# Kernel tuning notes

Hardware: AMD Instinct MI355X
Metric: run time of the kernel (lower is better)

Reference implementation:

```python
"""Hybrid diffusion / flow-matching backbone layer over latent tokens with a context prefix.

Inputs:
  x      (BATCH, SEQ, D_MODEL)      noisy latent tokens (flattened GRID_W-wide grid)
  c      (BATCH, D_MODEL)           per-sample conditioning vector
  ctx    (BATCH, CTX_LEN, D_MODEL)  context token sequence (un-noised prefix)
  c_ctx  (D_MODEL,)                 learned constant modulation vector for context tokens
  + per-layer weights (leading DEPTH axis) and the final RMSNorm gain.
Output:
  (BATCH, SEQ, D_MODEL) latent stream after DEPTH layers and a final RMSNorm.

Each layer: RMSNorm + adaLN modulation -> ONE combined input projection whose columns are
partitioned between (A) a short gated depthwise-conv mixer and (B) bidirectional multi-scale
retention (chunkwise-recurrent form, 2D rotary on latent q/k); each branch has a SiLU gate
path, its own projection to D_MODEL, the two branches are merged by per-channel sigmoid gates
computed from the input, then one output projection and an adaLN-gated residual add.
"""
import jax, jax.numpy as jnp
from jax import lax
import numpy as np

D_MODEL = 1024
BATCH = 4
SEQ = 4096
DEPTH = 1

CTX_LEN = 256
GRID_W = 64
CONV_WIDTH = D_MODEL
CONV_K = 3
RET_HEADS = 8
RET_DV = D_MODEL // RET_HEADS
RET_DK = RET_DV // 2
RET_QK_WIDTH = RET_HEADS * RET_DK
RET_V_WIDTH = RET_HEADS * RET_DV
CHUNK = 128
ROPE_BASE = 10000.0
EPS = 1e-6
IN_WIDTHS = (CONV_WIDTH, CONV_WIDTH, CONV_WIDTH, CONV_WIDTH,
             RET_QK_WIDTH, RET_QK_WIDTH, RET_V_WIDTH, RET_V_WIDTH, D_MODEL, D_MODEL)
SPLIT_POINTS = tuple(int(s) for s in np.cumsum(IN_WIDTHS)[:-1])
IN_WIDTH = int(sum(IN_WIDTHS))


def rmsnorm(x, w):
    x32 = x.astype(jnp.float32)
    y = x32 * lax.rsqrt(jnp.mean(x32 * x32, axis=-1, keepdims=True) + EPS)
    return (y * w.astype(jnp.float32)).astype(x.dtype)


def dwconv_centred(u, w, b):
    L = u.shape[1]
    pad = CONV_K // 2
    up = jnp.pad(u, ((0, 0), (pad, pad), (0, 0)))
    return sum(up[:, j:j + L] * w[j] for j in range(CONV_K)) + b


def to_heads(t, d):
    B_, L, _ = t.shape
    return t.reshape(B_, L, RET_HEADS, d).transpose(0, 2, 1, 3)


def rope2d(t):
    L = t.shape[2]
    rows = L // GRID_W
    row = jnp.repeat(jnp.arange(rows), GRID_W).astype(jnp.float32)
    col = jnp.tile(jnp.arange(GRID_W), rows).astype(jnp.float32)
    nf = RET_DK // 4
    inv = ROPE_BASE ** (-jnp.arange(nf, dtype=jnp.float32) / nf)
    ang = jnp.concatenate([row[:, None] * inv, col[:, None] * inv], axis=-1)
    cos = jnp.cos(ang).astype(t.dtype)
    sin = jnp.sin(ang).astype(t.dtype)
    half = RET_DK // 2
    t1, t2 = t[..., :half], t[..., half:]
    return jnp.concatenate([t1 * cos - t2 * sin, t1 * sin + t2 * cos], axis=-1)


def retention_scan(q, k, v, log_gamma, s0):
    """Chunkwise-recurrent retention, one direction.
    o_n = sum_{m<=n} gamma^{n-m} (q_n . k_m) v_m + gamma^{n+1} q_n S0.
    q, k: (B, H, L, dk); v: (B, H, L, dv); log_gamma: (H,); s0: (B, H, dk, dv)."""
    B_, H, L, dk = q.shape
    dv = v.shape[-1]
    n = L // CHUNK
    qc = q.astype(jnp.float32).reshape(B_, H, n, CHUNK, dk)
    kc = k.astype(jnp.float32).reshape(B_, H, n, CHUNK, dk)
    vc = v.astype(jnp.float32).reshape(B_, H, n, CHUNK, dv)
    idx = jnp.arange(CHUNK, dtype=jnp.float32)
    diff = idx[:, None] - idx[None, :]
    dmask = jnp.where(diff >= 0, jnp.exp(log_gamma[:, None, None] * jnp.maximum(diff, 0.0)), 0.0)
    scores = jnp.einsum('bhnid,bhnjd->bhnij', qc, kc) * dmask[None, :, None]
    inner = jnp.einsum('bhnij,bhnjv->bhniv', scores, vc)
    k_dec = jnp.exp(log_gamma[:, None] * (CHUNK - 1 - idx))
    kv = jnp.einsum('bhnjd,hj,bhnjv->bhndv', kc, k_dec, vc)
    chunk_decay = jnp.exp(log_gamma * CHUNK)[None, :, None, None]

    def step(s, kv_c):
        return chunk_decay * s + kv_c, s

    _, s_prev = lax.scan(step, s0.astype(jnp.float32), jnp.moveaxis(kv, 2, 0))
    s_prev = jnp.moveaxis(s_prev, 0, 2)
    q_dec = jnp.exp(log_gamma[:, None] * (idx + 1.0))
    cross = jnp.einsum('bhnid,hi,bhndv->bhniv', qc, q_dec, s_prev)
    return (inner + cross).reshape(B_, H, L, dv)


def bidir_retention(q, k, v, lg_f, lg_b, s0_f, s0_b):
    o_f = retention_scan(q, k, v, lg_f, s0_f)
    flip = lambda t: t[:, :, ::-1]
    o_b = retention_scan(flip(q), flip(k), flip(v), lg_b, s0_b)
    return o_f + flip(o_b)


def ctx_final_states(k, v, lg_f, lg_b):
    Lc = k.shape[2]
    m = jnp.arange(Lc, dtype=jnp.float32)
    k32 = k.astype(jnp.float32)
    v32 = v.astype(jnp.float32)
    dec_f = jnp.exp(lg_f[:, None] * (Lc - 1 - m))
    dec_b = jnp.exp(lg_b[:, None] * m)
    s_f = jnp.einsum('bhmd,hm,bhmv->bhdv', k32, dec_f, v32)
    s_b = jnp.einsum('bhmd,hm,bhmv->bhdv', k32, dec_b, v32)
    return s_f, s_b


def retention_groupnorm(ret, gn_w, dtype):
    mu = jnp.mean(ret, axis=-1, keepdims=True)
    var = jnp.mean(jnp.square(ret - mu), axis=-1, keepdims=True)
    rn = (ret - mu) * lax.rsqrt(var + EPS)
    B_, H, L, dv = rn.shape
    rn = rn.transpose(0, 2, 1, 3).reshape(B_, L, H * dv)
    return (rn * gn_w.astype(jnp.float32)).astype(dtype)


def split_heads(proj, rotary):
    h, bg, cg, za, q, k, v, zb, ga, gb = jnp.split(proj, SPLIT_POINTS, axis=-1)
    q = to_heads(q, RET_DK)
    k = to_heads(k, RET_DK) * (RET_DK ** -0.5)
    v = to_heads(v, RET_DV)
    if rotary:
        q, k = rope2d(q), rope2d(k)
    return (h, bg, cg, za, zb, ga, gb), (q, k, v)


def merge_branches(parts, ret, conv_w, conv_b, gn_w, w_a, w_b, w_out):
    h, bg, cg, za, zb, ga, gb = parts
    conv_out = dwconv_centred(cg * h, conv_w, conv_b)
    y_a = (jax.nn.silu(za) * bg * conv_out) @ w_a
    ret_n = retention_groupnorm(ret, gn_w, h.dtype)
    y_b = (jax.nn.silu(zb) * ret_n) @ w_b
    return (jax.nn.sigmoid(ga) * y_a + jax.nn.sigmoid(gb) * y_b) @ w_out


def setup_inputs(seed: int = 0) -> dict:
    key = jax.random.key(seed)
    ks = jax.random.split(key, 20)
    f32 = jnp.float32
    nrm = lambda k, shape, s: jax.random.normal(k, shape, f32) * s
    base_gamma = 1.0 - 2.0 ** (-5.0 - np.arange(RET_HEADS, dtype=np.float32))
    base_logit = jnp.asarray(np.log(base_gamma / (1.0 - base_gamma)), f32)
    decay_logit = base_logit[None, None, :] + nrm(ks[10], (DEPTH, 2, RET_HEADS), 0.1)
    return {
        "x": nrm(ks[0], (BATCH, SEQ, D_MODEL), 1.0),
        "c": nrm(ks[1], (BATCH, D_MODEL), 1.0),
        "ctx": nrm(ks[2], (BATCH, CTX_LEN, D_MODEL), 1.0),
        "c_ctx": nrm(ks[3], (D_MODEL,), 1.0),
        "norm_w": 1.0 + nrm(ks[4], (DEPTH, D_MODEL), 0.02),
        "ada_w": nrm(ks[5], (DEPTH, D_MODEL, 3 * D_MODEL), 0.5 * D_MODEL ** -0.5),
        "ada_b": nrm(ks[6], (DEPTH, 3 * D_MODEL), 0.02),
        "w_in": nrm(ks[7], (DEPTH, D_MODEL, IN_WIDTH), D_MODEL ** -0.5),
        "conv_w": nrm(ks[8], (DEPTH, CONV_K, CONV_WIDTH), CONV_K ** -0.5),
        "conv_b": nrm(ks[9], (DEPTH, CONV_WIDTH), 0.02),
        "decay_logit": decay_logit,
        "gn_w": 1.0 + nrm(ks[11], (DEPTH, RET_V_WIDTH), 0.02),
        "w_a": nrm(ks[12], (DEPTH, CONV_WIDTH, D_MODEL), CONV_WIDTH ** -0.5),
        "w_b": nrm(ks[13], (DEPTH, RET_V_WIDTH, D_MODEL), RET_V_WIDTH ** -0.5),
        "w_out": nrm(ks[14], (DEPTH, D_MODEL, D_MODEL), D_MODEL ** -0.5),
        "final_norm_w": 1.0 + nrm(ks[15], (D_MODEL,), 0.02),
    }


def reference(x, c, ctx, c_ctx, norm_w, ada_w, ada_b, w_in, conv_w, conv_b,
              decay_logit, gn_w, w_a, w_b, w_out, final_norm_w):
    for l in range(DEPTH):
        mod_x = jax.nn.silu(c) @ ada_w[l] + ada_b[l]
        sh_x, sc_x, g_x = jnp.split(mod_x[:, None, :], 3, axis=-1)
        mod_c = jax.nn.silu(c_ctx) @ ada_w[l] + ada_b[l]
        sh_c, sc_c, g_c = jnp.split(mod_c, 3, axis=-1)
        xm = rmsnorm(x, norm_w[l]) * (1.0 + sc_x) + sh_x
        cm = rmsnorm(ctx, norm_w[l]) * (1.0 + sc_c) + sh_c
        parts_x, (qx, kx, vx) = split_heads(xm @ w_in[l], rotary=True)
        parts_c, (qc, kc, vc) = split_heads(cm @ w_in[l], rotary=False)
        lg = jax.nn.log_sigmoid(decay_logit[l].astype(jnp.float32))
        s_f, s_b = ctx_final_states(kc, vc, lg[0], lg[1])
        ret_x = bidir_retention(qx, kx, vx, lg[0], lg[1], s_f, s_b)
        y_x = merge_branches(parts_x, ret_x, conv_w[l], conv_b[l], gn_w[l], w_a[l], w_b[l], w_out[l])
        if l < DEPTH - 1:
            zeros = jnp.zeros_like(s_f)
            ret_c = bidir_retention(qc, kc, vc, lg[0], lg[1], zeros, zeros)
            y_c = merge_branches(parts_c, ret_c, conv_w[l], conv_b[l], gn_w[l], w_a[l], w_b[l], w_out[l])
            ctx = ctx + g_c * y_c
        x = x + g_x * y_x
    return rmsnorm(x, final_norm_w)
```

## Files before the change

### kernel.hip

```cpp
#include <hip/hip_runtime.h>
#include <cstdio>
#include <cstdint>

#ifndef MK_LAUNCH_PER_PHASE
#define MK_LAUNCH_PER_PHASE 0
#endif
#ifndef MK_NAIVE_MASK
#define MK_NAIVE_MASK 0x00u
#endif

#ifndef MK_REP_MASK
#define MK_REP_MASK 0u
#endif
#ifndef MK_PHASES
#define MK_PHASES 0x1ff
#endif
#ifndef MK_NAIVE_AVAIL
#define MK_NAIVE_AVAIL 0xffu
#endif
#define DI __device__ __forceinline__
#define LAS __attribute__((address_space(3)))
typedef unsigned short bf16_t;
typedef float f32x4 __attribute__((ext_vector_type(4)));
typedef float f32x2 __attribute__((ext_vector_type(2)));
typedef unsigned u32x4 __attribute__((ext_vector_type(4)));
typedef unsigned u32x2 __attribute__((ext_vector_type(2)));
typedef short bf16x8 __attribute__((ext_vector_type(8)));
typedef short s16x4 __attribute__((ext_vector_type(4)));
typedef short v4i16_t __attribute__((ext_vector_type(4)));

constexpr int NB = 4, SEQ = 4096, DM = 1024, MTOK = NB * SEQ, CTXL = 256, MCTX = NB * CTXL, MALL = MTOK + MCTX;
constexpr int NIN = 9216, NH = 8, DK = 64, DV = 128, CHK = 128, NCHK = SEQ / CHK;
constexpr float EPS = 1e-6f;
constexpr size_t MiB = 1u << 20;
constexpr size_t WS_MOD = 0;
constexpr size_t WS_ROPE = 65536;
constexpr size_t WS_WA = 2 * MiB, WS_WB = 4 * MiB, WS_WOUT = 6 * MiB, WS_WIN = 8 * MiB;
constexpr size_t WS_XM = 26 * MiB;
constexpr size_t WS_KV = 8 * MiB;
constexpr size_t WS_KVC = 40 * MiB;
constexpr size_t WS_RET = 8 * MiB;
constexpr size_t WS_HC = 60 * MiB;
constexpr size_t WS_ST = 60 * MiB;
constexpr size_t WS_MM = 60 * MiB;
constexpr size_t WS_P = 92 * MiB;
constexpr size_t WS_Q = 124 * MiB, WS_K = 140 * MiB, WS_V = 156 * MiB, WS_SZB = 188 * MiB;
constexpr size_t WS_KC = 220 * MiB, WS_VC = 221 * MiB;
constexpr size_t WS_UB = 223 * MiB;
constexpr size_t WS_END = 255 * MiB;
constexpr int LDS_BYTES = 147456;
constexpr int LDS_MISC = 139264;
constexpr size_t WS_BAR = 131072, WS_BAR_BYTES = 16384;

DI float bf2f(bf16_t v) { return __uint_as_float((unsigned)v << 16); }
DI float bflo(unsigned w) { return __uint_as_float(w << 16); }
DI float bfhi(unsigned w) { return __uint_as_float(w & 0xffff0000u); }
typedef __bf16 bf16x2_t __attribute__((ext_vector_type(2)));
DI unsigned cvt_pk_bf16(float lo, float hi) { const f32x2 f = {lo, hi}; const bf16x2_t v = __builtin_convertvector(f, bf16x2_t); return __builtin_bit_cast(unsigned, v); }
DI bf16_t f2bf(float f) { return (bf16_t)(cvt_pk_bf16(f, 0.f) & 0xffffu); }
DI float wave_sum(float v) {
#pragma unroll
    for (int o = 1; o < 64; o <<= 1) v += __shfl_xor(v, o);
    return v;
}
struct Tid { int tid, lane, wave; };
DI Tid opaque_tid() { int t = threadIdx.x; asm volatile("" : "+v"(t)); Tid r; r.tid = t; r.lane = t & 63; r.wave = __builtin_amdgcn_readfirstlane(t >> 6); return r; }
DI float siluf(float x) { return x * __builtin_amdgcn_rcpf(1.f + __expf(-x)); }
DI float log2_gamma(const float* decay_logit, int dir, int h) {
    const float x = decay_logit[dir * NH + h];
    const float ls = fminf(x, 0.f) - log1pf(expf(-fabsf(x)));
    return ls * 1.4426950408889634f;
}

namespace pg8 {
constexpr int BM = 256, BK = 64, HALF = 128, HTB = HALF * BK * 2, STAGE_BYTES = 8 * HTB, NXCD = 8, WGM = 8;
DI int lds_byte(int r, int c) { const int st = (r >> 4) * 2 + (c >> 5), rr = r & 15, cc = c & 31, ob = rr * 64 + cc * 2; return st * 1024 + (ob ^ (((ob >> 9) & 1) << 5)); }
DI void stage_rc(int b, int& R, int& C) { const int st = b / 1024, sb = b % 1024, swz = sb ^ (((sb >> 9) & 1) << 5); R = (st >> 1) * 16 + swz / 64; C = (st & 1) * 32 + (swz % 64) / 2; }
DI int perm32(int rho) { const int n = rho >> 4, i = rho & 15; return 8 * (i >> 2) + 4 * n + (i & 3); }
struct Unit { int pm, pn; };
DI void tile_of(int L, int nM, int nN, Unit& u) {
    const int nwg = nM * nN; int wgid = L;
    { const int q = nwg / NXCD, r = nwg % NXCD, xcd = wgid % NXCD, off = wgid / NXCD; wgid = (xcd < r ? xcd * (q + 1) : r * (q + 1) + (xcd - r) * q) + off; }
    const int nig = WGM * nN, gid = wgid / nig, fm = gid * WGM, gsz = (nM - fm) < WGM ? (nM - fm) : WGM;
    u.pm = fm + ((wgid % nig) % gsz); u.pn = (wgid % nig) / gsz;
}
template <int NSEG, class Epi, class Sched>
DI void gemm_phase(LAS unsigned char* lds, const char* const (&Ab)[2], const char* const (&Bb)[2], const Sched& S, const Epi& E) {
    constexpr int K = 1024, NTS = K / BK;
    constexpr int nt = NSEG * NTS;
    const Tid T = opaque_tid();
    const int tid = T.tid, wid = T.wave, lane = T.lane, wr = wid >> 2, wc = wid & 3, fr = lane & 15, fq = lane >> 4;
    unsigned voffA[2], voffB[2];
#pragma unroll
    for (int i = 0; i < 2; ++i) { int R, C; stage_rc(tid * 16 + i * 8192, R, C); const int Rb = (R & ~31) + perm32(R & 31);
        voffA[i] = (unsigned)(R * K + C) * 2u; voffB[i] = (unsigned)(Rb * K + C) * 2u; }
    constexpr size_t kstep = (size_t)(BK * 2);
    constexpr size_t hstep = (size_t)HALF * K * 2;
    constexpr size_t tstep = 2 * hstep;
    const unsigned ldsw = (unsigned)wid * 1024u;
    const int aoff = lds_byte(wr * 64 + fr, fq * 8), boff = lds_byte(wc * 32 + fr, fq * 8);
#define PG8_SA(b, h) (((b) * 2 + (h)) * HTB)
#define PG8_SB(b, h) ((4 + (b) * 2 + (h)) * HTB)
#define PG8_STAGE(bufoff, gbase, voff) do { _Pragma("unroll") for (int _i = 0; _i < 2; ++_i) \
        __builtin_amdgcn_global_load_lds((const unsigned*)((const char*)(gbase) + (voff)[_i]), (LAS unsigned*)(lds + (bufoff) + ldsw + _i * 8192), 16, 0, 0); } while (0)
#define PG8_LDA(dst, b, h) do { _Pragma("unroll") for (int m = 0; m < 4; ++m) _Pragma("unroll") for (int k = 0; k < 2; ++k) dst[m][k] = *(const LAS bf16x8*)(lds + PG8_SA(b, h) + aoff + m * 2048 + k * 1024); } while (0)
#define PG8_LDB(dst, b, h) do { _Pragma("unroll") for (int n = 0; n < 2; ++n) _Pragma("unroll") for (int k = 0; k < 2; ++k) dst[n][k] = *(const LAS bf16x8*)(lds + PG8_SB(b, h) + boff + n * 2048 + k * 1024); } while (0)
#define PG8_MMA(ai, bj, At, Bt) do { __builtin_amdgcn_s_setprio(1); _Pragma("unroll") for (int m = 0; m < 4; ++m) _Pragma("unroll") for (int n = 0; n < 2; ++n) _Pragma("unroll") for (int k = 0; k < 2; ++k) \
        acc[ai][bj][m][n] = __builtin_amdgcn_mfma_f32_16x16x32_bf16(Bt[n][k], At[m][k], acc[ai][bj][m][n], 0, 0, 0); __builtin_amdgcn_s_setprio(0); } while (0)
#define PG8_WAIT_V(n) asm volatile("s_waitcnt vmcnt(" #n ")" ::: "memory")
#define PG8_WAIT_L(n) asm volatile("s_waitcnt lgkmcnt(" #n ")" ::: "memory")
#define PG8_BAR __builtin_amdgcn_s_barrier()
#define PG8_SCHED __builtin_amdgcn_sched_barrier(0)
#define PG8_TA(u, t) (Ab[(t) / NTS] + (size_t)(u).pm * tstep + (size_t)((t) % NTS) * kstep)
#define PG8_TB(u, t) (Bb[(t) / NTS] + (size_t)(u).pn * tstep + (size_t)((t) % NTS) * kstep)
    Unit cur, nxt; int ui = 0;
    if (!S.next(0, cur)) return;
    f32x4 acc[2][2][4][2];
#pragma unroll
    for (int a = 0; a < 2; ++a)
#pragma unroll
        for (int b = 0; b < 2; ++b)
#pragma unroll
            for (int m = 0; m < 4; ++m)
#pragma unroll
                for (int n = 0; n < 2; ++n) acc[a][b][m][n] = (f32x4){0.f, 0.f, 0.f, 0.f};
    bf16x8 At[4][2], B0[2][2], B1[2][2];
    {
        const char* cA = PG8_TA(cur, 0); const char* cB = PG8_TB(cur, 0);
        PG8_STAGE(PG8_SB(0, 0), cB, voffB); PG8_STAGE(PG8_SB(0, 1), cB + hstep, voffB); PG8_STAGE(PG8_SA(0, 0), cA, voffA); PG8_STAGE(PG8_SA(0, 1), cA + hstep, voffA);
        if (wr == 1) PG8_BAR;
        PG8_WAIT_V(2); PG8_BAR;
        PG8_STAGE(PG8_SB(1, 0), cB + kstep, voffB); PG8_STAGE(PG8_SA(1, 0), cA + kstep, voffA); PG8_STAGE(PG8_SB(1, 1), cB + hstep + kstep, voffB);
        PG8_WAIT_V(6); PG8_BAR;
    }
    for (;;) {
        const bool has_next = S.next(ui + 1, nxt);
        const Unit nu = has_next ? nxt : cur;
        for (int t = 0; t < nt; t += 2) {
            if (NSEG == 2 && t == NTS) E.mid(acc, cur, wr, wc, fr, fq);
            const bool last = (t == nt - 2);
            const char* a1 = PG8_TA(cur, t + 1);
            const char* a2 = last ? PG8_TA(nu, 0) : PG8_TA(cur, t + 2); const char* b2 = last ? PG8_TB(nu, 0) : PG8_TB(cur, t + 2);
            const char* a3 = a2 + kstep; const char* b3 = b2 + kstep;
            PG8_LDB(B0, 0, 0); PG8_LDB(B1, 0, 1); PG8_SCHED; PG8_LDA(At, 0, 0); PG8_STAGE(PG8_SA(1, 1), a1 + hstep, voffA);
            PG8_WAIT_V(8); PG8_WAIT_L(0); PG8_BAR; PG8_MMA(0, 0, At, B0); PG8_MMA(0, 1, At, B1); PG8_BAR; PG8_SCHED;
            PG8_LDA(At, 0, 1); PG8_STAGE(PG8_SB(0, 0), b2, voffB); PG8_STAGE(PG8_SB(0, 1), b2 + hstep, voffB); PG8_STAGE(PG8_SA(0, 0), a2, voffA);
            PG8_WAIT_V(8); PG8_WAIT_L(0); PG8_BAR; PG8_MMA(1, 0, At, B0); PG8_MMA(1, 1, At, B1); PG8_BAR; PG8_SCHED;
            PG8_LDB(B0, 1, 0); PG8_LDB(B1, 1, 1); PG8_SCHED; PG8_LDA(At, 1, 0); PG8_STAGE(PG8_SA(0, 1), a2 + hstep, voffA);
            PG8_WAIT_V(8); PG8_WAIT_L(0); PG8_BAR; PG8_MMA(0, 0, At, B0); PG8_MMA(0, 1, At, B1); PG8_BAR; PG8_SCHED;
            PG8_LDA(At, 1, 1); PG8_STAGE(PG8_SB(1, 0), b3, voffB); PG8_STAGE(PG8_SB(1, 1), b3 + hstep, voffB); PG8_STAGE(PG8_SA(1, 0), a3, voffA);
            PG8_WAIT_V(8); PG8_WAIT_L(0); PG8_BAR; PG8_MMA(1, 0, At, B0); PG8_MMA(1, 1, At, B1); PG8_BAR; PG8_SCHED;
        }
        if (wr == 0) PG8_BAR;
        E(acc, cur, wr, wc, fr, fq);
        if (!has_next) break;
#pragma unroll
        for (int a = 0; a < 2; ++a)
#pragma unroll
            for (int b = 0; b < 2; ++b)
#pragma unroll
                for (int m = 0; m < 4; ++m)
#pragma unroll
                    for (int n = 0; n < 2; ++n) acc[a][b][m][n] = (f32x4){0.f, 0.f, 0.f, 0.f};
        cur = nxt; ++ui;
        if (wr == 1) PG8_BAR;
    }
    PG8_WAIT_V(0);
    PG8_BAR;
#undef PG8_SA
#undef PG8_SB
#undef PG8_STAGE
#undef PG8_LDA
#undef PG8_LDB
#undef PG8_MMA
#undef PG8_WAIT_V
#undef PG8_WAIT_L
#undef PG8_BAR
#undef PG8_SCHED
#undef PG8_TA
#undef PG8_TB
}
}


#define XB_TMO      128
#define XB_XCNT(j)  (256  + 64 * (j))
#define XB_XSUB(j)  (1280 + 64 * (j))
#define XB_XGEN(j)  (2304 + 64 * (j))
#define XB_TOP      3328
#define XB_TOPGEN   3392
#define XCD_BAR_WORDS 3456
#define XB_SPIN_CAP (1u << 18)
DI unsigned xb_ld(unsigned* p)              { return __hip_atomic_load(p, __ATOMIC_RELAXED, __HIP_MEMORY_SCOPE_AGENT); }
DI unsigned xb_add(unsigned* p, unsigned v) { return __hip_atomic_fetch_add(p, v, __ATOMIC_RELAXED, __HIP_MEMORY_SCOPE_AGENT); }
DI unsigned xb_xcc_id() { return (unsigned)__builtin_amdgcn_s_getreg((3 << 11) | 20) & 0xFu; }
#define XB_SPIN(cond, bar) do { unsigned _sp = 0; while (cond) { __builtin_amdgcn_s_sleep(1); \
    if ((++_sp & 255u) == 0u) { if (xb_ld(&(bar)[XB_TMO])) break; if (_sp > XB_SPIN_CAP) { atomicAdd(&(bar)[XB_TMO], 1u); break; } } } } while (0)
struct XcdBarrier { unsigned* bar; unsigned x; volatile LAS unsigned* st; };
DI XcdBarrier xcd_barrier_post(unsigned* bar, volatile LAS unsigned* st) {
    XcdBarrier b; b.bar = bar; b.x = xb_xcc_id(); b.st = st;
    if (threadIdx.x == 0) (void)xb_add(&bar[XB_XCNT(b.x)], 1u);
    return b;
}
DI void xcd_barrier_complete(unsigned* bar, unsigned x, unsigned& nloc, unsigned& nx) {
    const unsigned G = gridDim.x * gridDim.y * gridDim.z;
// ... 335 lines not shown
DI void n4_recurrence(const Ctx& F) {
    const Tid T = opaque_tid();
    const int gw = blockIdx.x * 8 + T.wave, NGW = gridDim.x * 8, d = T.lane;
    for (int task = gw; task < 32 * 128; task += NGW) {
        const int bh = task >> 7, v = task & 127, b = bh >> 3, h = bh & 7;
        const float gf = exp2f(log2_gamma(F.decay_logit, 0, h)), gb = exp2f(log2_gamma(F.decay_logit, 1, h));
        float s = 0.f;
        for (int m = 0; m < CTXL; ++m) { const size_t t = (size_t)b * CTXL + m; s = gf * s + bf2f(F.KC[t * 512 + h * 64 + d]) * bf2f(F.VC[t * 1024 + h * 128 + v]); }
        const float sF = s; s = 0.f;
        for (int m = CTXL - 1; m >= 0; --m) { const size_t t = (size_t)b * CTXL + m; s = gb * s + bf2f(F.KC[t * 512 + h * 64 + d]) * bf2f(F.VC[t * 1024 + h * 128 + v]); }
        const float sB = s;
        s = sF;
        for (int n = 0; n < SEQ; ++n) { const size_t t = (size_t)b * SEQ + n; s = gf * s + bf2f(F.K[t * 512 + h * 64 + d]) * bf2f(F.V[t * 1024 + h * 128 + v]);
            const float o = wave_sum(bf2f(F.Q[t * 512 + h * 64 + d]) * s); if (d == 0) F.RET[t * 1024 + h * 128 + v] = o; }
        s = sB;
        for (int n = SEQ - 1; n >= 0; --n) { const size_t t = (size_t)b * SEQ + n; s = gb * s + bf2f(F.K[t * 512 + h * 64 + d]) * bf2f(F.V[t * 1024 + h * 128 + v]);
            const float o = wave_sum(bf2f(F.Q[t * 512 + h * 64 + d]) * s); if (d == 0) F.RET[t * 1024 + h * 128 + v] += o; }
    }
}
DI void n5_groupnorm(const Ctx& F) {
    const Tid T = opaque_tid();
    const int gw = blockIdx.x * 8 + T.wave, NGW = gridDim.x * 8;
    for (int task = gw; task < MTOK * NH; task += NGW) {
        const int t = task >> 3, h = task & 7; const size_t o = (size_t)t * 1024 + h * 128 + 2 * T.lane;
        const float a = F.RET[o], b = F.RET[o + 1];
        const float mu = wave_sum(a + b) * (1.f / 128.f); const float da = a - mu, db = b - mu;
        const float var = wave_sum(da * da + db * db) * (1.f / 128.f); const float rstd = 1.0f / sqrtf(var + EPS);
        const float ra = da * rstd * F.gn_w[h * 128 + 2 * T.lane], rb = db * rstd * F.gn_w[h * 128 + 2 * T.lane + 1];
        *(unsigned*)(F.UB + o) = cvt_pk_bf16(bf2f(F.SZB[o]) * ra, bf2f(F.SZB[o + 1]) * rb);
    }
}
DI void p5_ret(const Ctx& F) {
    const Tid T = opaque_tid();
    LAS unsigned char* KI = F.lds; LAS unsigned char* VI = F.lds + 20480; LAS unsigned char* SF = F.lds + 57344; LAS unsigned char* SB = F.lds + 75776;
    const int tid = T.tid, lane = T.lane, w = T.wave, g = lane >> 4, q = (lane & 15) >> 2, p = lane & 3, l15 = lane & 15;
    for (int it = blockIdx.x; it < 1024; it += gridDim.x) {
        const int bh = it >> 5, c = it & 31, h = bh & 7; const size_t tok0 = (size_t)(bh >> 3) * SEQ + c * CHK;
        const bf16_t* kp = F.K + tok0 * 512 + h * 64; const bf16_t* vp = F.V + tok0 * 1024 + h * 128; const bf16_t* qp = F.Q + tok0 * 512 + h * 64;
        const bf16_t* stf = F.ST + ((size_t)(0 * 32 + bh) * 32 + c) * 8192; const bf16_t* stb = F.ST + ((size_t)(1 * 32 + bh) * 32 + c) * 8192;
        const float l2f = log2_gamma(F.decay_logit, 0, h), l2b = log2_gamma(F.decay_logit, 1, h);
        { const int row = tid >> 2, seg = tid & 3;
#pragma unroll
            for (int i = 0; i < 2; ++i) *(LAS u32x4*)(KI + row * 160 + seg * 32 + 16 * i) = *(const u32x4*)(kp + (size_t)row * 512 + seg * 16 + 8 * i);
#pragma unroll
            for (int i = 0; i < 4; ++i) *(LAS u32x4*)(VI + row * 288 + seg * 64 + 16 * i) = *(const u32x4*)(vp + (size_t)row * 1024 + seg * 32 + 8 * i);
#pragma unroll
            for (int i = 0; i < 2; ++i) { *(LAS u32x4*)(SF + row * 144 + seg * 32 + 16 * i) = *(const u32x4*)(stf + row * 64 + seg * 16 + 8 * i);
                *(LAS u32x4*)(SB + row * 144 + seg * 32 + 16 * i) = *(const u32x4*)(stb + row * 64 + seg * 16 + 8 * i); }
        }
        const int il = 16 * w + l15;
        bf16x8 qf[2];
#pragma unroll
        for (int ks = 0; ks < 2; ++ks) qf[ks] = *(const bf16x8*)(qp + (size_t)il * 512 + 32 * ks + 8 * g);
        __syncthreads();
        f32x4 accS[8];
#pragma unroll
        for (int jb = 0; jb < 8; ++jb) { accS[jb] = (f32x4){0.f, 0.f, 0.f, 0.f};
#pragma unroll
            for (int ks = 0; ks < 2; ++ks) { const bf16x8 kf = *(const LAS bf16x8*)(KI + (16 * jb + l15) * 160 + (32 * ks + 8 * g) * 2);
                accS[jb] = __builtin_amdgcn_mfma_f32_16x16x32_bf16(kf, qf[ks], accS[jb], 0, 0, 0); } }
        bf16x8 pf[4];
#pragma unroll
        for (int s = 0; s < 4; ++s) { float pv[8];
#pragma unroll
            for (int e = 0; e < 8; ++e) { const int jb = 2 * s + (e >> 2), r = e & 3, j = 16 * jb + 4 * g + r, df = il - j;
                float mk = 0.f; if (df >= 0) mk += exp2f(l2f * (float)df); if (df <= 0) mk += exp2f(l2b * (float)(-df));
                pv[e] = accS[jb][r] * mk; }
            u32x4 pw; pw.x = cvt_pk_bf16(pv[0], pv[1]); pw.y = cvt_pk_bf16(pv[2], pv[3]); pw.z = cvt_pk_bf16(pv[4], pv[5]); pw.w = cvt_pk_bf16(pv[6], pv[7]);
            pf[s] = __builtin_bit_cast(bf16x8, pw); }
        const float decf = exp2f(l2f * (float)(il + 1)), decb = exp2f(l2b * (float)(128 - il));
        f32x4 accO[8];
#pragma unroll
        for (int vb = 0; vb < 8; ++vb) { f32x4 o = (f32x4){0.f, 0.f, 0.f, 0.f};
#pragma unroll
            for (int s = 0; s < 4; ++s) { const bf16x8 vf = tr2(VI + (32 * s + 4 * g + q) * 288 + (16 * vb + 4 * p) * 2, 16 * 288);
                o = __builtin_amdgcn_mfma_f32_16x16x32_bf16(vf, pf[s], o, 0, 0, 0); }
            f32x4 tf = (f32x4){0.f, 0.f, 0.f, 0.f}, tb = (f32x4){0.f, 0.f, 0.f, 0.f};
#pragma unroll
            for (int ks = 0; ks < 2; ++ks) { const bf16x8 sf = *(const LAS bf16x8*)(SF + (16 * vb + l15) * 144 + (32 * ks + 8 * g) * 2);
                const bf16x8 sb = *(const LAS bf16x8*)(SB + (16 * vb + l15) * 144 + (32 * ks + 8 * g) * 2);
                tf = __builtin_amdgcn_mfma_f32_16x16x32_bf16(sf, qf[ks], tf, 0, 0, 0); tb = __builtin_amdgcn_mfma_f32_16x16x32_bf16(sb, qf[ks], tb, 0, 0, 0); }
            accO[vb] = o + tf * decf + tb * decb; __builtin_amdgcn_sched_barrier(0); }
        float sm = 0.f;
#pragma unroll
        for (int vb = 0; vb < 8; ++vb) sm += (accO[vb].x + accO[vb].y) + (accO[vb].z + accO[vb].w);
        sm += __shfl_xor(sm, 16); sm += __shfl_xor(sm, 32);
        const float mu = sm * (1.f / 128.f); float sq = 0.f;
#pragma unroll
        for (int vb = 0; vb < 8; ++vb) { accO[vb] = accO[vb] - mu; sq += (accO[vb].x * accO[vb].x + accO[vb].y * accO[vb].y) + (accO[vb].z * accO[vb].z + accO[vb].w * accO[vb].w); }
        sq += __shfl_xor(sq, 16); sq += __shfl_xor(sq, 32);
        const float rstd = 1.0f / sqrtf(sq * (1.f / 128.f) + EPS);
        __syncthreads();
#pragma unroll
        for (int vb = 0; vb < 8; ++vb) { const f32x4 gw = *(const f32x4*)(F.gn_w + h * 128 + 16 * vb + 4 * g); const f32x4 o = accO[vb] * rstd * gw;
            u32x2 ow; ow.x = cvt_pk_bf16(o.x, o.y); ow.y = cvt_pk_bf16(o.z, o.w);
            *(LAS u32x2*)(VI + il * 288 + (16 * vb + 4 * g) * 2) = ow; }
        __syncthreads();
        { const int row = tid >> 2, seg = tid & 3; const size_t go = (tok0 + row) * 1024 + h * 128 + seg * 32;
#pragma unroll
            for (int i = 0; i < 4; ++i) { const u32x4 o = *(const LAS u32x4*)(VI + row * 288 + seg * 64 + 16 * i); const u32x4 z = *(const u32x4*)(F.SZB + go + 8 * i);
                u32x4 r; r.x = cvt_pk_bf16(bflo(o.x) * bflo(z.x), bfhi(o.x) * bfhi(z.x)); r.y = cvt_pk_bf16(bflo(o.y) * bflo(z.y), bfhi(o.y) * bfhi(z.y));
                r.z = cvt_pk_bf16(bflo(o.z) * bflo(z.z), bfhi(o.z) * bfhi(z.z)); r.w = cvt_pk_bf16(bflo(o.w) * bflo(z.w), bfhi(o.w) * bfhi(z.w));
                *(u32x4*)(F.UB + go + 8 * i) = r; } }
        __syncthreads();
    }
}
struct SchedSq { int G, c; DI bool next(int i, pg8::Unit& u) const { const int L = i * G + c; if (L >= 256) return false; pg8::tile_of(L, 64, 4, u); return true; } };
struct EpiAB {
    const bf16_t* R; const bf16_t* SGB; bf16_t* MM;
    DI void mid(f32x4 (&acc)[2][2][4][2], const pg8::Unit& u, int wr, int wc, int fr, int fq) const { apply<false>(acc, u, wr, wc, fr, fq); }
    DI void operator()(const f32x4 (&acc)[2][2][4][2], const pg8::Unit& u, int wr, int wc, int fr, int fq) const { apply<true>(const_cast<f32x4 (&)[2][2][4][2]>(acc), u, wr, wc, fr, fq); }
    template <bool FIN> DI void apply(f32x4 (&acc)[2][2][4][2], const pg8::Unit& u, int wr, int wc, int fr, int fq) const {
        const bf16_t* src = FIN ? SGB : R;
        const size_t base = (size_t)(u.pm * 256 + wr * 64 + fr) * 1024 + u.pn * 256 + wc * 32 + 8 * fq;
#pragma unroll
        for (int am = 0; am < 4; ++am) { const int ai = am >> 1;
            u32x4 gv[4][2];
#pragma unroll
            for (int m = 2 * (am & 1); m < 2 * (am & 1) + 2; ++m)
#pragma unroll
                for (int bj = 0; bj < 2; ++bj) gv[m][bj] = *(const u32x4*)(src + base + (size_t)(ai * 128 + m * 16) * 1024 + bj * 128);
#pragma unroll
            for (int m = 2 * (am & 1); m < 2 * (am & 1) + 2; ++m)
#pragma unroll
                for (int bj = 0; bj < 2; ++bj) { const u32x4 gq = gv[m][bj];
                    f32x4 a = acc[ai][bj][m][0], b = acc[ai][bj][m][1];
                    a.x *= bflo(gq.x); a.y *= bfhi(gq.x); a.z *= bflo(gq.y); a.w *= bfhi(gq.y); b.x *= bflo(gq.z); b.y *= bfhi(gq.z); b.z *= bflo(gq.w); b.w *= bfhi(gq.w);
                    if (FIN) { u32x4 w; w.x = cvt_pk_bf16(a.x, a.y); w.y = cvt_pk_bf16(a.z, a.w); w.z = cvt_pk_bf16(b.x, b.y); w.w = cvt_pk_bf16(b.z, b.w);
                        *(u32x4*)(MM + base + (size_t)(ai * 128 + m * 16) * 1024 + bj * 128) = w; }
                    else { acc[ai][bj][m][0] = a; acc[ai][bj][m][1] = b; } }
            asm volatile("" ::: "memory");
        }
    }
};
struct EpiOut {
    const float* x; const float* MOD; float* out;
    DI void mid(f32x4 (&)[2][2][4][2], const pg8::Unit&, int, int, int, int) const {}
    DI void operator()(const f32x4 (&acc)[2][2][4][2], const pg8::Unit& u, int wr, int wc, int fr, int fq) const {
        const int col0 = u.pn * 256 + wc * 32 + 8 * fq; const float* gp = MOD + (u.pm >> 4) * 3072 + 2048 + col0;
        f32x4 gx[2][2];
#pragma unroll
        for (int bj = 0; bj < 2; ++bj)
#pragma unroll
            for (int n = 0; n < 2; ++n) gx[bj][n] = *(const f32x4*)(gp + bj * 128 + 4 * n);
#pragma unroll
        for (int ai = 0; ai < 2; ++ai)
#pragma unroll
            for (int m = 0; m < 4; ++m) { const size_t off = (size_t)(u.pm * 256 + ai * 128 + wr * 64 + m * 16 + fr) * 1024 + col0;
#pragma unroll
                for (int bj = 0; bj < 2; ++bj)
#pragma unroll
                    for (int n = 0; n < 2; ++n) { const f32x4 xv = *(const f32x4*)(x + off + bj * 128 + 4 * n); *(f32x4*)(out + off + bj * 128 + 4 * n) = xv + gx[bj][n] * acc[ai][bj][m][n]; }
                if (m & 1) asm volatile("" ::: "memory"); }
    }
};
DI void n6_ab(const Ctx& F) {
    const Tid T = opaque_tid();
    const size_t NT = (size_t)gridDim.x * 512, gt = (size_t)blockIdx.x * 512 + T.tid;
    for (size_t idx = gt; idx < (size_t)(MTOK / 4) * 1024; idx += NT) {
        const int n = (int)(idx & 1023), t0 = (int)(idx >> 10) * 4; float ya[4] = {0.f, 0.f, 0.f, 0.f}, yb[4] = {0.f, 0.f, 0.f, 0.f};
        for (int k = 0; k < 1024; ++k) { const float wa = F.w_a[(size_t)k * 1024 + n], wb = F.w_b[(size_t)k * 1024 + n];
#pragma unroll
            for (int j = 0; j < 4; ++j) { ya[j] += bf2f(F.P[(size_t)(t0 + j) * 1024 + k]) * wa; yb[j] += bf2f(F.UB[(size_t)(t0 + j) * 1024 + k]) * wb; } }
#pragma unroll
        for (int j = 0; j < 4; ++j) { const size_t o = (size_t)(t0 + j) * 1024 + n; const float sgb = bf2f(F.SGB[o]), sga = bf2f(F.R[o]) * sgb; F.MM[o] = f2bf(sga * ya[j] + sgb * yb[j]); }
    }
}
DI void n7_out(const Ctx& F) {
    const Tid T = opaque_tid();
    const size_t NT = (size_t)gridDim.x * 512, gt = (size_t)blockIdx.x * 512 + T.tid;
    for (size_t idx = gt; idx < (size_t)(MTOK / 4) * 1024; idx += NT) {
        const int n = (int)(idx & 1023), t0 = (int)(idx >> 10) * 4; float y[4] = {0.f, 0.f, 0.f, 0.f};
        for (int k = 0; k < 1024; ++k) { const float w = F.w_out[(size_t)k * 1024 + n];
#pragma unroll
            for (int j = 0; j < 4; ++j) y[j] += bf2f(F.MM[(size_t)(t0 + j) * 1024 + k]) * w; }
#pragma unroll
        for (int j = 0; j < 4; ++j) { const size_t o = (size_t)(t0 + j) * 1024 + n; F.out[o] = F.x[o] + F.MOD[((t0 + j) >> 12) * 3072 + 2048 + n] * y[j]; }
    }
}
DI void p8_final(const Ctx& F) {
    const Tid T = opaque_tid();
    const int gw = blockIdx.x * 8 + T.wave, NGW = gridDim.x * 8;
    for (int m = gw; m < MTOK; m += NGW) {
        f32x4* xr = (f32x4*)(F.out + (size_t)m * DM);
        f32x4 v[4]; float ss = 0.f;
#pragma unroll
        for (int j = 0; j < 4; ++j) { v[j] = xr[T.lane + 64 * j]; ss += (v[j].x * v[j].x + v[j].y * v[j].y) + (v[j].z * v[j].z + v[j].w * v[j].w); }
        const float rstd = 1.0f / sqrtf(wave_sum(ss) * (1.f / DM) + EPS);
#pragma unroll
        for (int j = 0; j < 4; ++j) { const f32x4 w = *(const f32x4*)(F.final_w + 4 * (T.lane + 64 * j)); xr[T.lane + 64 * j] = v[j] * rstd * w; }
    }
}

constexpr int NPH = 9;
__global__ void __launch_bounds__(512, 2) fwd_kernel(Args args) {
    extern __shared__ __attribute__((aligned(16))) unsigned char lds_raw[];
    Ctx F;
    F.lds = (LAS unsigned char*)lds_raw;
    if (threadIdx.x < 16) ((LAS unsigned*)(F.lds + LDS_MISC))[threadIdx.x] = 0u;
    __syncthreads();
    const XcdBarrier bar = xcd_barrier_post((unsigned*)(args.ws + WS_BAR), (volatile LAS unsigned*)(F.lds + LDS_MISC));
    F.x = args.in[0]; F.c = args.in[1]; F.ctx = args.in[2]; F.c_ctx = args.in[3]; F.norm_w = args.in[4]; F.ada_w = args.in[5]; F.ada_b = args.in[6]; F.w_in = args.in[7];
    F.conv_w = args.in[8]; F.conv_b = args.in[9]; F.decay_logit = args.in[10]; F.gn_w = args.in[11]; F.w_a = args.in[12]; F.w_b = args.in[13]; F.w_out = args.in[14]; F.final_w = args.in[15];
    F.out = args.out; unsigned char* ws = args.ws; F.ws = ws;
    F.MOD = (float*)(ws + WS_MOD); F.ROPE = (f32x2*)(ws + WS_ROPE);
    F.WA = (bf16_t*)(ws + WS_WA); F.WB = (bf16_t*)(ws + WS_WB); F.WOUT = (bf16_t*)(ws + WS_WOUT); F.WIN = (bf16_t*)(ws + WS_WIN); F.XM = (bf16_t*)(ws + WS_XM);
    F.KV = (bf16_t*)(ws + WS_KV); F.KVC = (bf16_t*)(ws + WS_KVC); F.HC = (bf16_t*)(ws + WS_HC); F.ST = (bf16_t*)(ws + WS_ST); F.MM = (bf16_t*)(ws + WS_MM);
    F.P = (bf16_t*)(ws + WS_P); F.Q = (bf16_t*)(ws + WS_Q); F.K = (bf16_t*)(ws + WS_K); F.V = (bf16_t*)(ws + WS_V); F.SZB = (bf16_t*)(ws + WS_SZB);
    F.KC = (bf16_t*)(ws + WS_KC); F.VC = (bf16_t*)(ws + WS_VC); F.UB = (bf16_t*)(ws + WS_UB);
    F.R = (bf16_t*)args.out; F.SGB = (bf16_t*)args.out + (size_t)MTOK * DM;
    F.RET = (float*)(ws + WS_RET);
    const int lo = args.ph_lo, hi = args.ph_hi; const unsigned naive = args.naive;
#define IN(k) (lo <= (k) && (k) < hi && ((MK_PHASES >> (k)) & 1))
#define NAIVE(k) (((naive & MK_NAIVE_AVAIL) >> (k)) & 1u)
#define SEAM(k) do { if (IN(k) && IN((k) + 1)) xcd_barrier(bar); } while (0)
#define REP(k) for (int rep_ = 0; rep_ < 1 + (int)((MK_REP_MASK >> (k)) & 1u); ++rep_)
    if (IN(0)) REP(0) { p0_prologue(F); } SEAM(0);
    if (IN(1)) REP(1) { p1_rows(F); } SEAM(1);
    if (IN(2)) REP(2) {
        if (NAIVE(2)) n2_inproj(F);
        else { const char* const Ab[2] = {(const char*)F.XM, (const char*)F.XM}; const char* const Bb[2] = {(const char*)F.WIN, (const char*)F.WIN};
            Sched1 S{(int)gridDim.x, (int)blockIdx.x}; Epi1 E{F.ws, F.R, F.SGB, F.ROPE};
            pg8::gemm_phase<1, Epi1, Sched1>(F.lds, Ab, Bb, S, E); }
    } SEAM(2);
    if (IN(3)) { REP(3) { if (!NAIVE(3)) p3_kv(F); } p3_ua(F); } SEAM(3);
    if (IN(4)) REP(4) { if (NAIVE(4)) n4_recurrence(F); else p4_scan(F); } SEAM(4);
    if (IN(5)) REP(5) { if (NAIVE(5)) n5_groupnorm(F); else p5_ret(F); } SEAM(5);
    if (IN(6)) REP(6) {
        if (NAIVE(6)) n6_ab(F);
        else { const char* const Ab[2] = {(const char*)F.P, (const char*)F.UB}; const char* const Bb[2] = {(const char*)F.WA, (const char*)F.WB};
            SchedSq S{(int)gridDim.x, (int)blockIdx.x}; EpiAB E{F.R, F.SGB, F.MM};
            pg8::gemm_phase<2, EpiAB, SchedSq>(F.lds, Ab, Bb, S, E); }
    } SEAM(6);
    if (IN(7)) REP(7) {
        if (NAIVE(7)) n7_out(F);
        else { const char* const Ab[2] = {(const char*)F.MM, (const char*)F.MM}; const char* const Bb[2] = {(const char*)F.WOUT, (const char*)F.WOUT};
            SchedSq S{(int)gridDim.x, (int)blockIdx.x}; EpiOut E{F.x, F.MOD, F.out};
            pg8::gemm_phase<1, EpiOut, SchedSq>(F.lds, Ab, Bb, S, E); }
    } SEAM(7);
    if (IN(8)) { p8_final(F); }
#undef IN
#undef NAIVE
#undef SEAM
}

extern "C" void kernel_launch(void* const* d_in, const int* in_sizes, int n_in, void* d_out, int out_size, void* d_ws, size_t ws_size, hipStream_t stream) {
    static int grid = 0;
    if (grid == 0) {
        if (n_in != 16 || out_size != MTOK * DM || ws_size < WS_END) { fprintf(stderr, "kernel_launch: unexpected shapes (n_in %d out %d ws %zu)\n", n_in, out_size, ws_size); grid = -1; return; }
        int dev = 0, cus = 0, per_cu = 0;
        hipGetDevice(&dev); hipDeviceGetAttribute(&cus, hipDeviceAttributeMultiprocessorCount, dev);
        hipFuncSetAttribute((const void*)fwd_kernel, hipFuncAttributeMaxDynamicSharedMemorySize, LDS_BYTES);
        hipOccupancyMaxActiveBlocksPerMultiprocessor(&per_cu, (const void*)fwd_kernel, 512, LDS_BYTES);
        if (per_cu < 1) { fprintf(stderr, "kernel_launch: occupancy query says %d blocks/CU\n", per_cu); per_cu = 1; }
        grid = cus;
        (void)hipGetLastError();
    }
    if (grid < 0) return;
    Args a{};
    for (int i = 0; i < 16; ++i) a.in[i] = (const float*)d_in[i];
    a.out = (float*)d_out; a.ws = (unsigned char*)d_ws; a.naive = MK_NAIVE_MASK;
#if MK_LAUNCH_PER_PHASE
    for (int ph = 0; ph < NPH; ++ph) { a.ph_lo = ph; a.ph_hi = ph + 1; hipLaunchKernelGGL(fwd_kernel, dim3(grid), dim3(512), LDS_BYTES, stream, a); }
#else
    a.ph_lo = 0; a.ph_hi = NPH;
    hipMemsetAsync((unsigned char*)d_ws + WS_BAR, 0, WS_BAR_BYTES, stream);
    hipLaunchKernelGGL(fwd_kernel, dim3(grid), dim3(512), LDS_BYTES, stream, a);
#endif
}
```

Before: 662.8 us.

## Fuse final RMSNorm into output-projection GEMM epilogue via cross-block row-sum exchange

The output-projection epilogue now computes the residual-updated rows, writes per-row partial sums of squares to a global slot array, and waits on a per-row-tile counter until all four column tiles have contributed. It then computes the row rsqrt, applies the final norm weight, and writes the output directly. This removes the grid-wide seam and the separate final-norm pass, which re-read the full output. The cost is a spin-wait between blocks that share a row tile, which relies on all four column tiles being co-scheduled, plus a larger barrier memset.

```diff
diff --git a/kernel.hip b/kernel.hip
--- a/kernel.hip
+++ b/kernel.hip
@@ -50,7 +50,9 @@
 constexpr size_t WS_END = 255 * MiB;
 constexpr int LDS_BYTES = 147456;
 constexpr int LDS_MISC = 139264;
-constexpr size_t WS_BAR = 131072, WS_BAR_BYTES = 16384;
+constexpr size_t WS_BAR = 131072, WS_BAR_BYTES = 65536;
+constexpr size_t WS_PCNT = WS_BAR + 16384, WS_SLOTS = 1 * MiB;
+constexpr int LDS_TAB = 132096;
 
 DI float bf2f(bf16_t v) { return __uint_as_float((unsigned)v << 16); }
 DI float bflo(unsigned w) { return __uint_as_float(w << 16); }
@@ -692,6 +694,61 @@
 #pragma unroll
                     for (int n = 0; n < 2; ++n) { const f32x4 xv = *(const f32x4*)(x + off + bj * 128 + 4 * n); *(f32x4*)(out + off + bj * 128 + 4 * n) = xv + gx[bj][n] * acc[ai][bj][m][n]; }
                 if (m & 1) asm volatile("" ::: "memory"); }
+    }
+};
+struct EpiOutNorm {
+    const float* x; const float* MOD; float* out; const float* fw; float* slots; unsigned* cnt; LAS float* tab;
+    DI void mid(f32x4 (&)[2][2][4][2], const pg8::Unit&, int, int, int, int) const {}
+    DI void operator()(const f32x4 (&acc_)[2][2][4][2], const pg8::Unit& u, int wr, int wc, int fr, int fq) const {
+        f32x4 (&acc)[2][2][4][2] = const_cast<f32x4 (&)[2][2][4][2]>(acc_);
+        const int col0 = u.pn * 256 + wc * 32 + 8 * fq; const float* gp = MOD + (u.pm >> 4) * 3072 + 2048 + col0;
+        f32x4 gx[2][2];
+#pragma unroll
+        for (int bj = 0; bj < 2; ++bj)
+#pragma unroll
+            for (int n = 0; n < 2; ++n) gx[bj][n] = *(const f32x4*)(gp + bj * 128 + 4 * n);
+#pragma unroll
+        for (int ai = 0; ai < 2; ++ai)
+#pragma unroll
+            for (int m = 0; m < 4; ++m) { const int row = u.pm * 256 + ai * 128 + wr * 64 + m * 16 + fr; const size_t off = (size_t)row * 1024 + col0; float ss = 0.f;
+#pragma unroll
+                for (int bj = 0; bj < 2; ++bj)
+#pragma unroll
+                    for (int n = 0; n < 2; ++n) { const f32x4 xv = *(const f32x4*)(x + off + bj * 128 + 4 * n); const f32x4 v = xv + gx[bj][n] * acc[ai][bj][m][n]; acc[ai][bj][m][n] = v;
+                        ss += (v.x * v.x + v.y * v.y) + (v.z * v.z + v.w * v.w); }
+                ss += __shfl_xor(ss, 16); ss += __shfl_xor(ss, 32);
+                if (fq == 0) __hip_atomic_store(slots + (size_t)row * 16 + u.pn * 4 + wc, ss, __ATOMIC_RELAXED, __HIP_MEMORY_SCOPE_AGENT);
+                if (m & 1) asm volatile("" ::: "memory"); }
+        asm volatile("s_waitcnt vmcnt(0)" ::: "memory");
+        __syncthreads();
+        if (threadIdx.x == 0) {
+            unsigned* c = cnt + 64 * u.pm;
+            __hip_atomic_fetch_add(c, 1u, __ATOMIC_RELAXED, __HIP_MEMORY_SCOPE_AGENT);
+            unsigned sp = 0;
+            while (__hip_atomic_load(c, __ATOMIC_RELAXED, __HIP_MEMORY_SCOPE_AGENT) < 4u) { __builtin_amdgcn_s_sleep(1); if (++sp > (1u << 22)) break; }
+            __builtin_amdgcn_fence(__ATOMIC_ACQUIRE, "agent");
+            asm volatile("s_waitcnt vmcnt(0)" ::: "memory");
+        }
+        __syncthreads();
+        { const int t = threadIdx.x, row = t >> 1, half = t & 1; const float* sp = slots + (size_t)(u.pm * 256 + row) * 16 + half * 8; float s = 0.f;
+#pragma unroll
+            for (int j = 0; j < 8; ++j) s += __hip_atomic_load(sp + j, __ATOMIC_RELAXED, __HIP_MEMORY_SCOPE_AGENT);
+            s += __shfl_xor(s, 1);
+            if (half == 0) tab[row] = 1.0f / sqrtf(s * (1.f / 1024.f) + EPS); }
+        __syncthreads();
+        f32x4 fv[2][2];
+#pragma unroll
+        for (int bj = 0; bj < 2; ++bj)
+#pragma unroll
+            for (int n = 0; n < 2; ++n) fv[bj][n] = *(const f32x4*)(fw + col0 + bj * 128 + 4 * n);
+#pragma unroll
+        for (int ai = 0; ai < 2; ++ai)
+#pragma unroll
+            for (int m = 0; m < 4; ++m) { const int rl = ai * 128 + wr * 64 + m * 16 + fr; const float r = tab[rl]; const size_t off = (size_t)(u.pm * 256 + rl) * 1024 + col0;
+#pragma unroll
+                for (int bj = 0; bj < 2; ++bj)
+#pragma unroll
+                    for (int n = 0; n < 2; ++n) *(f32x4*)(out + off + bj * 128 + 4 * n) = acc[ai][bj][m][n] * r * fv[bj][n]; }
     }
 };
 DI void n6_ab(const Ctx& F) {
@@ -775,10 +832,11 @@
     if (IN(7)) REP(7) {
         if (NAIVE(7)) n7_out(F);
         else { const char* const Ab[2] = {(const char*)F.MM, (const char*)F.MM}; const char* const Bb[2] = {(const char*)F.WOUT, (const char*)F.WOUT};
-            SchedSq S{(int)gridDim.x, (int)blockIdx.x}; EpiOut E{F.x, F.MOD, F.out};
-            pg8::gemm_phase<1, EpiOut, SchedSq>(F.lds, Ab, Bb, S, E); }
-    } SEAM(7);
-    if (IN(8)) { p8_final(F); }
+            SchedSq S{(int)gridDim.x, (int)blockIdx.x};
+            EpiOutNorm E{F.x, F.MOD, F.out, F.final_w, (float*)(F.ws + WS_SLOTS), (unsigned*)(F.ws + WS_PCNT), (LAS float*)(F.lds + LDS_TAB)};
+            pg8::gemm_phase<1, EpiOutNorm, SchedSq>(F.lds, Ab, Bb, S, E); }
+    }
+    if (NAIVE(7)) { SEAM(7); if (IN(8)) { p8_final(F); } }
 #undef IN
 #undef NAIVE
 #undef SEAM
@@ -800,11 +858,11 @@
     Args a{};
     for (int i = 0; i < 16; ++i) a.in[i] = (const float*)d_in[i];
     a.out = (float*)d_out; a.ws = (unsigned char*)d_ws; a.naive = MK_NAIVE_MASK;
+    hipMemsetAsync((unsigned char*)d_ws + WS_BAR, 0, WS_BAR_BYTES, stream);
 #if MK_LAUNCH_PER_PHASE
     for (int ph = 0; ph < NPH; ++ph) { a.ph_lo = ph; a.ph_hi = ph + 1; hipLaunchKernelGGL(fwd_kernel, dim3(grid), dim3(512), LDS_BYTES, stream, a); }
 #else
     a.ph_lo = 0; a.ph_hi = NPH;
-    hipMemsetAsync((unsigned char*)d_ws + WS_BAR, 0, WS_BAR_BYTES, stream);
     hipLaunchKernelGGL(fwd_kernel, dim3(grid), dim3(512), LDS_BYTES, stream, a);
 #endif
 }
```

After: 644.7 us. -2.7%, faster.
